# Optimization experiments

Measured on AMD Instinct MI355X. Metric: run time of the kernel, lower is better.

## Reference

```python
import jax, jax.numpy as jnp
from jax import lax
import numpy as np

D_MODEL = 1024
BATCH = 8
SEQ = 4096
DEPTH = 1

HEAD_DIM = 64
BLK = 128
RMS_EPS = 1e-6
NSA_HEADS = 8
NSA_KV_GROUPS = 2
NSA_CMP_LEN = 32
NSA_CMP_STRIDE = 16
NSA_CMP_HIDDEN = 256
NSA_SLC_LEN = 64
NSA_N_SEL = 16
NSA_WINDOW = 512
DIL_CONFIGS = ((128, 1), (512, 4), (2048, 16))
DIL_HEADS_PER_GROUP = 4
DIL_HEADS = DIL_HEADS_PER_GROUP * len(DIL_CONFIGS)
D_FF = ((8 * D_MODEL // 3 + 127) // 128) * 128
Q_NSA = NSA_HEADS * HEAD_DIM
KV_NSA = NSA_KV_GROUPS * HEAD_DIM
GATE_NSA = NSA_HEADS * 3
QKV_DIL = DIL_HEADS * HEAD_DIM
IN_DIM = Q_NSA + 6 * KV_NSA + GATE_NSA + 3 * QKV_DIL + 2 * D_MODEL
DIL_OUT = DIL_HEADS_PER_GROUP * HEAD_DIM


def rms_norm(x, g):
    xf = x.astype(jnp.float32)
    y = xf * lax.rsqrt(jnp.mean(xf * xf, axis=-1, keepdims=True) + RMS_EPS)
    return (y * g.astype(jnp.float32)).astype(x.dtype)


def swiglu(x, w_gate, w_up, w_down):
    return (jax.nn.silu(x @ w_gate) * (x @ w_up)) @ w_down


def alibi_slopes(n):
    return jnp.asarray(2.0 ** (-8.0 * np.arange(1, n + 1) / n), dtype=jnp.float32)


def masked_softmax(s, mask):
    s = jnp.where(mask, s, -jnp.inf)
    m = jnp.max(s, axis=-1, keepdims=True)
    m = jnp.where(jnp.isfinite(m), m, 0.0)
    p = jnp.exp(s - m)
    den = jnp.maximum(jnp.sum(p, axis=-1, keepdims=True), 1e-30)
    return p / den, (m + jnp.log(den))[..., 0]


def banded_attention(q, k, v, n_prev, max_back, step, slopes):
    N, L, H, hd = q.shape
    G = k.shape[2]
    rep = H // G
    nb = L // BLK
    W = (n_prev + 1) * BLK
    qb = q.reshape(N, nb, BLK, G, rep, hd)

    def windows(t):
        tp = jnp.pad(t, ((0, 0), (n_prev * BLK, 0), (0, 0), (0, 0))).reshape(N, nb + n_prev, BLK, G, hd)
        return jnp.concatenate([tp[:, j:j + nb] for j in range(n_prev + 1)], axis=2)

    kw, vw = windows(k), windows(v)
    s = jnp.einsum('nbqgrd,nbkgd->nbgrqk', qb, kw, preferred_element_type=jnp.float32) * hd ** -0.5
    diff = (jnp.arange(BLK)[:, None] + n_prev * BLK) - jnp.arange(W)[None, :]
    key_abs = jnp.arange(nb)[:, None] * BLK - n_prev * BLK + jnp.arange(W)[None, :]
    s = s - slopes.reshape(G, rep)[:, :, None, None] * (diff * step).astype(jnp.float32)
    mask = ((diff >= 0) & (diff <= max_back))[None, None, None, None] & (key_abs >= 0)[None, :, None, None, None, :]
    p, lse = masked_softmax(s, mask)
    o = jnp.einsum('nbgrqk,nbkgd->nbqgrd', p.astype(v.dtype), vw).reshape(N, L, H, hd)
    lse = lse.transpose(0, 1, 4, 2, 3).reshape(N, L, H)
    return o, lse


def nsa_attention(q, k_cmp, v_cmp, k_slc, v_slc, k_win, v_win, gates,
                  pe_k, w_ck1, w_ck2, pe_v, w_cv1, w_cv2):
    B, S, H, hd = q.shape
    G = NSA_KV_GROUPS
    rep = H // G
    scale = hd ** -0.5
    slopes = alibi_slopes(H)
    sl_gr = slopes.reshape(G, rep)
    pos = jnp.arange(S)
    qg = q.reshape(B, S, G, rep, hd)

    n_cmp = (S - NSA_CMP_LEN) // NSA_CMP_STRIDE + 1
    blk_idx = jnp.arange(n_cmp)[:, None] * NSA_CMP_STRIDE + jnp.arange(NSA_CMP_LEN)[None, :]

    def compress(t, pe, w1, w2):
        tb = t[:, blk_idx] + pe[None, None, :, None, :]
        tb = tb.transpose(0, 1, 3, 2, 4).reshape(B, n_cmp, G, NSA_CMP_LEN * hd)
        return jax.nn.gelu(tb @ w1) @ w2

    kc = compress(k_cmp, pe_k, w_ck1, w_ck2)
    vc = compress(v_cmp, pe_v, w_cv1, w_cv2)
    cmp_end = jnp.arange(n_cmp) * NSA_CMP_STRIDE + NSA_CMP_LEN - 1
    dist_c = pos[:, None] - cmp_end[None, :]
    s_c = jnp.einsum('bsgrd,bcgd->bgrsc', qg, kc, preferred_element_type=jnp.float32) * scale
    s_c = s_c - sl_gr[:, :, None, None] * dist_c.astype(jnp.float32)
    p_cmp, _ = masked_softmax(s_c, dist_c >= 0)
    o_cmp = jnp.einsum('bgrsc,bcgd->bsgrd', p_cmp.astype(vc.dtype), vc).reshape(B, S, H, hd)

    n_slc = S // NSA_SLC_LEN
    c_start = jnp.arange(n_cmp) * NSA_CMP_STRIDE
    s_start = jnp.arange(n_slc) * NSA_SLC_LEN
    overlap = jnp.clip(jnp.minimum(c_start[:, None] + NSA_CMP_LEN, s_start[None, :] + NSA_SLC_LEN)
                       - jnp.maximum(c_start[:, None], s_start[None, :]), 0, None).astype(jnp.float32) / NSA_CMP_LEN
    imp = jnp.einsum('bgrsc,cj->bsgj', p_cmp, overlap)
    jb = jnp.arange(n_slc)[None, :]
    own = (pos // NSA_SLC_LEN)[:, None]
    forced = (jb == 0) | (jb == own) | (jb == own - 1)
    valid = jb * NSA_SLC_LEN <= pos[:, None]
    imp = jnp.where(forced[None, :, None, :], jnp.inf, jnp.where(valid[None, :, None, :], imp, -jnp.inf))
    n_sel = min(NSA_N_SEL, n_slc)
    _, sel = lax.top_k(imp, n_sel)

    kb = k_slc.reshape(B, n_slc, NSA_SLC_LEN, G, hd).transpose(0, 3, 1, 2, 4)
    vb = v_slc.reshape(B, n_slc, NSA_SLC_LEN, G, hd).transpose(0, 3, 1, 2, 4)
    nqb = S // BLK
    bi = jnp.arange(B)[:, None, None, None]
    gi = jnp.arange(G)[None, :, None, None]
    n_keys = n_sel * NSA_SLC_LEN

    def slc_block(args):
        qblk, selblk, qpos = args
        idx = selblk.transpose(0, 2, 1, 3)
        kg = kb[bi, gi, idx].reshape(B, G, BLK, n_keys, hd)
        vg = vb[bi, gi, idx].reshape(B, G, BLK, n_keys, hd)
        kpos = (idx[..., None] * NSA_SLC_LEN + jnp.arange(NSA_SLC_LEN)).reshape(B, G, BLK, n_keys)
        dist = qpos[None, None, :, None] - kpos
        s = jnp.einsum('bqgrd,bgqkd->bgrqk', qblk, kg, preferred_element_type=jnp.float32) * scale
        s = s - sl_gr[None, :, :, None, None] * dist[:, :, None].astype(jnp.float32)
        p, _ = masked_softmax(s, (dist >= 0)[:, :, None])
        return jnp.einsum('bgrqk,bgqkd->bqgrd', p.astype(vg.dtype), vg)

    xs = (qg.reshape(B, nqb, BLK, G, rep, hd).swapaxes(0, 1),
          sel.reshape(B, nqb, BLK, G, n_sel).swapaxes(0, 1),
          pos.reshape(nqb, BLK))
    o_slc = lax.map(slc_block, xs).swapaxes(0, 1).reshape(B, S, H, hd)

    o_win, _ = banded_attention(q, k_win, v_win, NSA_WINDOW // BLK, NSA_WINDOW - 1, 1, slopes)

    g = jax.nn.sigmoid(gates)
    return g[..., 0:1] * o_cmp + g[..., 1:2] * o_slc + g[..., 2:3] * o_win


def dilated_attention(q, k, v):
    B, S, _, hd = q.shape
    hpg = DIL_HEADS_PER_GROUP
    slopes = alibi_slopes(DIL_HEADS).reshape(len(DIL_CONFIGS), hpg)
    outs, lses = [], []
    for gidx, (window, dil) in enumerate(DIL_CONFIGS):
        Lp = -(-S // (dil * BLK)) * dil * BLK
        Ls = Lp // dil

        def strided(t):
            t = jnp.pad(t[:, :, gidx * hpg:(gidx + 1) * hpg], ((0, 0), (0, Lp - S), (0, 0), (0, 0)))
            return t.reshape(B, Ls, dil, hpg, hd).transpose(0, 2, 1, 3, 4).reshape(B * dil, Ls, hpg, hd)

        o, lse = banded_attention(strided(q), strided(k), strided(v), 1, window // dil, dil, slopes[gidx])
        outs.append(o.reshape(B, dil, Ls, hpg, hd).transpose(0, 2, 1, 3, 4).reshape(B, Lp, hpg, hd)[:, :S])
        lses.append(lse.reshape(B, dil, Ls, hpg).transpose(0, 2, 1, 3).reshape(B, Lp, hpg)[:, :S])
    w = jax.nn.softmax(jnp.stack(lses), axis=0)
    o = jnp.sum(w[..., None] * jnp.stack(outs).astype(jnp.float32), axis=0)
    return o.astype(q.dtype)


def token_mixer(h, w_in, pe_k, w_ck1, w_ck2, pe_v, w_cv1, w_cv2, w_nsa_o, w_dil_o, w_mix_out):
    B, S, _ = h.shape
    proj = h @ w_in
    sizes = [Q_NSA, 6 * KV_NSA, GATE_NSA, 3 * QKV_DIL, 2 * D_MODEL]
    q_n, kv_n, g_n, qkv_d, merge = jnp.split(proj, np.cumsum(sizes)[:-1].tolist(), axis=-1)
    q_n = q_n.reshape(B, S, NSA_HEADS, HEAD_DIM)
    kv_n = kv_n.reshape(B, S, 6, NSA_KV_GROUPS, HEAD_DIM)
    g_n = g_n.reshape(B, S, NSA_HEADS, 3)
    o_nsa = nsa_attention(q_n, kv_n[:, :, 0], kv_n[:, :, 1], kv_n[:, :, 2], kv_n[:, :, 3],
                          kv_n[:, :, 4], kv_n[:, :, 5], g_n, pe_k, w_ck1, w_ck2, pe_v, w_cv1, w_cv2)
    qkv_d = qkv_d.reshape(B, S, 3, DIL_HEADS, HEAD_DIM)
    o_dil = dilated_attention(qkv_d[:, :, 0], qkv_d[:, :, 1], qkv_d[:, :, 2])
    y_nsa = o_nsa.reshape(B, S, Q_NSA) @ w_nsa_o
    y_dil = o_dil.reshape(B, S, DIL_OUT) @ w_dil_o
    g_a, g_b = jnp.split(merge, 2, axis=-1)
    y = jax.nn.sigmoid(g_a) * y_nsa + jax.nn.sigmoid(g_b) * y_dil
    return y @ w_mix_out


def setup_inputs(seed: int = 0) -> dict:
    key = jax.random.key(seed)
    ks = iter(jax.random.split(key, 32))

    def w(shape, fan_in):
        return jax.random.normal(next(ks), (DEPTH,) + shape, jnp.float32) * fan_in ** -0.5

    def gain():
        return 1.0 + 0.01 * jax.random.normal(next(ks), (DEPTH, D_MODEL), jnp.float32)

    inp = {}
    inp["x"] = jax.random.normal(next(ks), (BATCH, SEQ, D_MODEL), jnp.float32)
    inp["ffn1_pre"] = gain()
    inp["ffn1_post"] = gain()
    inp["ffn1_w_gate"] = w((D_MODEL, D_FF), D_MODEL)
    inp["ffn1_w_up"] = w((D_MODEL, D_FF), D_MODEL)
    inp["ffn1_w_down"] = w((D_FF, D_MODEL), D_FF)
    inp["mix_pre"] = gain()
    inp["mix_post"] = gain()
    inp["w_in"] = w((D_MODEL, IN_DIM), D_MODEL)
    inp["nsa_pe_k"] = 0.1 * jax.random.normal(next(ks), (DEPTH, NSA_CMP_LEN, HEAD_DIM), jnp.float32)
    inp["nsa_w_ck1"] = w((NSA_CMP_LEN * HEAD_DIM, NSA_CMP_HIDDEN), NSA_CMP_LEN * HEAD_DIM)
    inp["nsa_w_ck2"] = w((NSA_CMP_HIDDEN, HEAD_DIM), NSA_CMP_HIDDEN)
    inp["nsa_pe_v"] = 0.1 * jax.random.normal(next(ks), (DEPTH, NSA_CMP_LEN, HEAD_DIM), jnp.float32)
    inp["nsa_w_cv1"] = w((NSA_CMP_LEN * HEAD_DIM, NSA_CMP_HIDDEN), NSA_CMP_LEN * HEAD_DIM)
    inp["nsa_w_cv2"] = w((NSA_CMP_HIDDEN, HEAD_DIM), NSA_CMP_HIDDEN)
    inp["w_nsa_o"] = w((Q_NSA, D_MODEL), Q_NSA)
    inp["w_dil_o"] = w((DIL_OUT, D_MODEL), DIL_OUT)
    inp["w_mix_out"] = w((D_MODEL, D_MODEL), D_MODEL)
    inp["ffn2_pre"] = gain()
    inp["ffn2_post"] = gain()
    inp["ffn2_w_gate"] = w((D_MODEL, D_FF), D_MODEL)
    inp["ffn2_w_up"] = w((D_MODEL, D_FF), D_MODEL)
    inp["ffn2_w_down"] = w((D_FF, D_MODEL), D_FF)
    return inp


def reference(x, ffn1_pre, ffn1_post, ffn1_w_gate, ffn1_w_up, ffn1_w_down,
              mix_pre, mix_post, w_in, nsa_pe_k, nsa_w_ck1, nsa_w_ck2,
              nsa_pe_v, nsa_w_cv1, nsa_w_cv2, w_nsa_o, w_dil_o, w_mix_out,
              ffn2_pre, ffn2_post, ffn2_w_gate, ffn2_w_up, ffn2_w_down):
    for l in range(DEPTH):
        h = rms_norm(x, ffn1_pre[l])
        x = x + 0.5 * rms_norm(swiglu(h, ffn1_w_gate[l], ffn1_w_up[l], ffn1_w_down[l]), ffn1_post[l])
        h = rms_norm(x, mix_pre[l])
# ... rest of the reference not shown
```

## Files before the change

### kernel.hip

```cpp
#include <hip/hip_runtime.h>
#include <hip/hip_cooperative_groups.h>
#include <cstdio>
#include <cstdint>
namespace cg = cooperative_groups;

#define LAS __attribute__((address_space(3)))
typedef unsigned short bf16_t;
typedef short bf16x8 __attribute__((ext_vector_type(8)));
typedef short s16x4 __attribute__((ext_vector_type(4)));
typedef float f32x2 __attribute__((ext_vector_type(2)));
typedef float f32x4 __attribute__((ext_vector_type(4)));
typedef float f32x16 __attribute__((ext_vector_type(16)));
typedef unsigned u32x2 __attribute__((ext_vector_type(2)));
typedef unsigned u32x4 __attribute__((ext_vector_type(4)));

constexpr int BATCH = 8, SEQ = 4096, T = BATCH * SEQ, D = 1024, FF = 2816, NGU = 2 * FF;
constexpr int IN_DIM = 5656;
constexpr int PITCH = 3840;
constexpr int C_QN = 0, C_KV = 512, C_DIL = 1280, C_GN = 3584;
constexpr int NCMP = 255;
constexpr int QGP = 576;
constexpr size_t KVN_OFF = (size_t)T * QGP, DILS_OFF = KVN_OFF + (size_t)12 * T * 64;
constexpr float LOG2E = 1.4426950408889634f;
constexpr float RMS_EPS = 1e-6f;
// ... 169 lines not shown
#pragma unroll
            for (int b = 0; b < 2; ++b)
#pragma unroll
                for (int m = 0; m < 4; ++m)
#pragma unroll
                    for (int n = 0; n < 2; ++n) acc[a][b][m][n] = (f32x4){0.f, 0.f, 0.f, 0.f};
        cur = nxt; cA = nA; cB = nB; ++ui;
        if constexpr (ALIGN_EPI) { if (wr == 1) PG8_BAR; }
    }
    PG8_WAIT_V(0);
    if constexpr (!ALIGN_EPI) { if (wr == 0) PG8_BAR; }
    PG8_BAR;
#undef PG8_SA
#undef PG8_SB
#undef PG8_STAGE
#undef PG8_LDA
#undef PG8_LDB
#undef PG8_MMA
#undef PG8_WAIT_V
#undef PG8_WAIT_L
#undef PG8_BAR
#undef PG8_SCHED
}
}

struct Args { const float* in[23]; float* out; unsigned char* ws; int ph_lo, ph_hi; };

enum { W_GU1 = 0, W_D1, W_GU2, W_D2, W_IN, W_GA, W_GB, W_N, W_DIL, W_MIX, W_CK1, W_CV1, W_CK2, W_CV2, W_NMAT };
struct MatDesc { int K, Nd; size_t wsoff; };
__device__ __forceinline__ MatDesc mat_desc(int m) {
    switch (m) {
        case W_GU1: return {D, NGU, WS_WGU1};
        case W_D1: return {FF, D, WS_WD1};
        case W_GU2: return {D, NGU, WS_WGU2};
        case W_D2: return {FF, D, WS_WD2};
        case W_IN: return {D, PITCH, WS_WIN};
        case W_GA: return {D, D, WS_WGA};
        case W_GB: return {D, D, WS_WGB};
        case W_N: return {512, D, WS_WN};
        case W_DIL: return {256, D, WS_WDIL};
        case W_MIX: return {D, D, WS_WMIX};
        case W_CK1: return {2048, 256, WS_WCK1};
        case W_CV1: return {2048, 256, WS_WCV1};
        case W_CK2: return {256, 64, WS_SELM};
        default: return {256, 64, WS_SELM + 0x8000};
    }
}
__device__ __forceinline__ const float* mat_src(const Args& a, int m, int n, int& ldw) {
    switch (m) {
        case W_GU1: case W_GU2: { ldw = FF; const int c = (n >> 3) * 4 + (n & 3); const int gi = (m == W_GU1) ? 3 : 20; return ((n & 4) ? a.in[gi + 1] : a.in[gi]) + c; }
        case W_D1: ldw = D; return a.in[5] + n;
        case W_D2: ldw = D; return a.in[22] + n;
        case W_IN: { ldw = IN_DIM; int c; if (n < 1280) c = n; else if (n < 3584) c = n + 24; else if (n < 3608) c = n - 3584 + 1280; else return nullptr; return a.in[8] + c; }
        case W_GA: ldw = IN_DIM; return a.in[8] + 3608 + n;
        case W_GB: ldw = IN_DIM; return a.in[8] + 4632 + n;
        case W_N: ldw = D; return a.in[15] + n;
        case W_DIL: ldw = D; return a.in[16] + n;
        case W_MIX: ldw = D; return a.in[17] + n;
        case W_CK1: ldw = 256; return a.in[10] + n;
        case W_CV1: ldw = 256; return a.in[13] + n;
        case W_CK2: ldw = 64; return a.in[11] + n;
        default: ldw = 64; return a.in[14] + n;
    }
}
__device__ __forceinline__ void transpose_item(const Args& a, int m, int item, int lane) {
    const MatDesc md = mat_desc(m);
    const int nblk = md.Nd / 64, kb = item / nblk, nb = item % nblk, k0 = 64 * kb, n0 = 64 * nb;
    int ldw = 0; const float* src = mat_src(a, m, n0 + lane, ldw);
    float v[64];
    if (src) {
        const float* p = src + (size_t)k0 * ldw;
#pragma unroll
        for (int kk = 0; kk < 64; ++kk) v[kk] = p[(size_t)kk * ldw];
    } else {
#pragma unroll
        for (int kk = 0; kk < 64; ++kk) v[kk] = 0.f;
    }
    u32x4* dst = (u32x4*)((bf16_t*)(a.ws + md.wsoff) + (size_t)(n0 + lane) * md.K + k0);
#pragma unroll
    for (int c = 0; c < 8; ++c) { u32x4 o; o.x = pk2(v[8 * c], v[8 * c + 1]); o.y = pk2(v[8 * c + 2], v[8 * c + 3]); o.z = pk2(v[8 * c + 4], v[8 * c + 5]); o.w = pk2(v[8 * c + 6], v[8 * c + 7]); dst[c] = o; }
}

template <bool XIN16, bool XO16>
__device__ __forceinline__ void row_pass(const void* xin_, const bf16_t* y, float scale, const float* gpost, void* xo_, const float* gnext, bf16_t* hout, int gw, int ngw, int lane) {
    const float* xin = (const float*)xin_; const bf16_t* xin16 = (const bf16_t*)xin_; float* xo = (float*)xo_; bf16_t* xo16 = (bf16_t*)xo_;
    f32x4 nv[4]; u32x2 ny[4];
#pragma unroll
    for (int j = 0; j < 4; ++j) { nv[j] = (f32x4){0.f, 0.f, 0.f, 0.f}; ny[j] = (u32x2){0u, 0u}; }
    if (gw < T) {
        if (XIN16) { const u32x2* xr = (const u32x2*)(xin16 + (size_t)gw * D) + lane;
#pragma unroll
            for (int j = 0; j < 4; ++j) { const u32x2 w = xr[64 * j]; nv[j] = (f32x4){bflo(w.x), bfhi(w.x), bflo(w.y), bfhi(w.y)}; } }
        else { const f32x4* xr = (const f32x4*)(xin + (size_t)gw * D) + lane;
#pragma unroll
            for (int j = 0; j < 4; ++j) nv[j] = xr[64 * j]; }
        if (y) { const u32x2* yr = (const u32x2*)(y + (size_t)gw * D) + lane;
#pragma unroll
            for (int j = 0; j < 4; ++j) ny[j] = yr[64 * j]; }
    }
    for (int m = gw; m < T; m += ngw) {
        f32x4 v[4]; u32x2 yw[4];
#pragma unroll
        for (int j = 0; j < 4; ++j) { v[j] = nv[j]; yw[j] = ny[j]; }
        const int mn = m + ngw;
        if (mn < T) {
            if (XIN16) { const u32x2* xr = (const u32x2*)(xin16 + (size_t)mn * D) + lane;
#pragma unroll
                for (int j = 0; j < 4; ++j) { const u32x2 w = xr[64 * j]; nv[j] = (f32x4){bflo(w.x), bfhi(w.x), bflo(w.y), bfhi(w.y)}; } }
            else { const f32x4* xr = (const f32x4*)(xin + (size_t)mn * D) + lane;
#pragma unroll
                for (int j = 0; j < 4; ++j) nv[j] = xr[64 * j]; }
            if (y) { const u32x2* yr = (const u32x2*)(y + (size_t)mn * D) + lane;
#pragma unroll
                for (int j = 0; j < 4; ++j) ny[j] = yr[64 * j]; }
        }
        if (y) {
            f32x4 yv[4]; float s = 0.f;
#pragma unroll
            for (int j = 0; j < 4; ++j) { const u32x2 w = yw[j]; yv[j] = (f32x4){bflo(w.x), bfhi(w.x), bflo(w.y), bfhi(w.y)}; s += (yv[j].x * yv[j].x + yv[j].y * yv[j].y) + (yv[j].z * yv[j].z + yv[j].w * yv[j].w); }
            const float rs = rsqrtf(wave_sum(s) * (1.f / D) + RMS_EPS) * scale;
#pragma unroll
            for (int j = 0; j < 4; ++j) { const f32x4 g = ((const f32x4*)gpost)[lane + 64 * j]; v[j] = v[j] + yv[j] * rs * g; }
            if (XO16) { u32x2* xw = (u32x2*)(xo16 + (size_t)m * D) + lane;
#pragma unroll
                for (int j = 0; j < 4; ++j) { u32x2 w; w.x = pk2(v[j].x, v[j].y); w.y = pk2(v[j].z, v[j].w); xw[64 * j] = w; } }
            else { f32x4* xw = (f32x4*)(xo + (size_t)m * D) + lane;
#pragma unroll
                for (int j = 0; j < 4; ++j) xw[64 * j] = v[j]; }
        }
        if (hout) {
            float s = 0.f;
#pragma unroll
            for (int j = 0; j < 4; ++j) s += (v[j].x * v[j].x + v[j].y * v[j].y) + (v[j].z * v[j].z + v[j].w * v[j].w);
            const float rs = rsqrtf(wave_sum(s) * (1.f / D) + RMS_EPS);
            u32x2* hw = (u32x2*)(hout + (size_t)m * D) + lane;
#pragma unroll
            for (int j = 0; j < 4; ++j) { const f32x4 g = ((const f32x4*)gnext)[lane + 64 * j]; const f32x4 o = v[j] * rs * g; u32x2 w; w.x = pk2(o.x, o.y); w.y = pk2(o.z, o.w); hw[64 * j] = w; }
        }
    }
}

constexpr int KP = 144, VP = 192;
constexpr int KST = 64 * KP, VST = 64 * VP;
constexpr int ATT_K0 = 0, ATT_V0 = 2 * KST;
constexpr int ATT_MISC = ATT_V0 + 2 * VST;
constexpr int ATT_SELL = ATT_MISC + 128;
constexpr int ATT_IMP = 44032;
constexpr int ATT_ACC = 110592;
enum { AT_BAND = 0, AT_CMP = 1, AT_SEL = 2 };
enum { MD_ONLINE = 0, MD_STATS = 1, MD_NORM = 2 };

__device__ __forceinline__ s16x4 tr16(const LAS unsigned char* p) {
    return __builtin_bit_cast(s16x4, __builtin_amdgcn_ds_read_tr16_b64_v4i16((LAS s16x4*)p));
}
__device__ __forceinline__ float xhalf_max(float m) {
    auto rr = __builtin_amdgcn_permlane32_swap(__builtin_bit_cast(unsigned, m), __builtin_bit_cast(unsigned, m), false, false);
    return fmaxf(__builtin_bit_cast(float, rr[0]), __builtin_bit_cast(float, rr[1]));
}

struct AttnWave {
    bf16x8 qf[4];
    f32x16 o[2];
    float kb[16];
    float m, l;
    int iq, i0w;
    int jlo, jhi;
    float c1, sb;
    int j0;
    int max_back;
    unsigned long long mysel;
    float mfin, invl;
    bool started;
};

template <int TYPE, int MODE>
__device__ __forceinline__ void attn_stage(AttnWave& W, const LAS unsigned char* Kl, const LAS unsigned char* Vl, int cur, int lane, LAS float* imp  , bool wave_skip_sel) {
    const int r32 = lane & 31, h = lane >> 5;
    const int jt = 64 * cur;
    {
        bool skip = (jt + 63 < W.jlo) || (jt > W.jhi);
        if (TYPE == AT_SEL) skip = skip || wave_skip_sel;
        if (TYPE == AT_CMP && MODE == MD_NORM) skip = false;
        if (skip) return;
    }
    bool lane_on = true;
    if (TYPE == AT_SEL) lane_on = ((W.mysel >> cur) & 1ull) != 0ull;
    const float ref = (MODE == MD_NORM) ? W.mfin : W.m;
    float base0 = W.sb * (float)(jt - W.j0) - ref;
    if (TYPE == AT_SEL) base0 = lane_on ? base0 : -INFINITY;
    const float base1 = base0 + 32.0f * W.sb;
    f32x16 s0, s1;
#pragma unroll
    for (int r = 0; r < 16; ++r) { s0[r] = W.kb[r] + base0; s1[r] = W.kb[r] + base1; }
    const LAS unsigned char* kp = Kl + r32 * KP + h * 16;
    bf16x8 kf0[4], kf1[4];
#pragma unroll
    for (int ds = 0; ds < 4; ++ds) { kf0[ds] = *(const LAS bf16x8*)(kp + ds * 32); kf1[ds] = *(const LAS bf16x8*)(kp + 32 * KP + ds * 32); }
    __builtin_amdgcn_sched_barrier(0);
#pragma unroll
    for (int ds = 0; ds < 4; ++ds) {
        s0 = __builtin_amdgcn_mfma_f32_32x32x16_bf16(kf0[ds], W.qf[ds], s0, 0, 0, 0);
        s1 = __builtin_amdgcn_mfma_f32_32x32x16_bf16(kf1[ds], W.qf[ds], s1, 0, 0, 0);
    }
    const LAS unsigned char* vp = Vl + (4 * h + ((lane & 15) >> 2)) * VP + (16 * ((lane >> 4) & 1) + 4 * (lane & 3)) * 2;
    s16x4 vlo[4][2], vhi[4][2];
    if (MODE != MD_STATS) {
#pragma unroll
        for (int s4 = 0; s4 < 4; ++s4)
#pragma unroll
            for (int blk = 0; blk < 2; ++blk) { vlo[s4][blk] = tr16(vp + (16 * s4) * VP + blk * 64); vhi[s4][blk] = tr16(vp + (16 * s4 + 8) * VP + blk * 64); }
    }
    __builtin_amdgcn_sched_barrier(0);
    float x0[16], x1[16];
#pragma unroll
    for (int r = 0; r < 16; ++r) { x0[r] = s0[r]; x1[r] = s1[r]; }
    if (TYPE == AT_BAND) {
        const bool interior = (jt + 63 <= W.i0w) && (W.i0w + 31 - jt <= W.max_back);
        if (!interior) {
            const int d = W.iq - jt - 4 * h;
#pragma unroll
            for (int r = 0; r < 16; ++r) { const int cr = (r & 3) + 8 * (r >> 2);
                x0[r] = ((unsigned)(d - cr) <= (unsigned)W.max_back) ? x0[r] : -INFINITY;
                x1[r] = ((unsigned)(d - 32 - cr) <= (unsigned)W.max_back) ? x1[r] : -INFINITY; }
        }
    } else if (TYPE == AT_CMP) {
        int lim = (W.iq - 31) >> 4; lim = lim > NCMP - 1 ? NCMP - 1 : lim; lim -= jt + 4 * h;
#pragma unroll
        for (int r = 0; r < 16; ++r) { const int cr = (r & 3) + 8 * (r >> 2); x0[r] = (cr <= lim) ? x0[r] : -INFINITY; x1[r] = (cr + 32 <= lim) ? x1[r] : -INFINITY; }
    } else {
        if (jt + 63 > W.i0w) {
            const int d = W.iq - jt - 4 * h;
#pragma unroll
            for (int r = 0; r < 16; ++r) { const int cr = (r & 3) + 8 * (r >> 2); x0[r] = (cr <= d) ? x0[r] : -INFINITY; x1[r] = (cr + 32 <= d) ? x1[r] : -INFINITY; }
        }
    }
    float p0[16], p1[16];
    if (MODE != MD_NORM) {
        float ma = fmaxf(fmaxf(x0[0], x0[1]), fmaxf(x0[2], x0[3])), mb = fmaxf(fmaxf(x1[0], x1[1]), fmaxf(x1[2], x1[3]));
#pragma unroll
        for (int r = 4; r < 16; r += 4) { ma = fmaxf(ma, fmaxf(fmaxf(x0[r], x0[r + 1]), fmaxf(x0[r + 2], x0[r + 3]))); mb = fmaxf(mb, fmaxf(fmaxf(x1[r], x1[r + 1]), fmaxf(x1[r + 2], x1[r + 3]))); }
        const float gmx = xhalf_max(fmaxf(ma, mb));
        const bool need = W.started ? (gmx > 60.0f) : (gmx > -INFINITY);
        if (__builtin_amdgcn_ballot_w64(need) != 0ull) {
            const float delta = need ? gmx : 0.f;
            const float f = W.started ? __builtin_amdgcn_exp2f(-delta) : 1.0f;
            W.m += delta; W.started = W.started || need;
            W.l *= f;
#pragma unroll
            for (int r = 0; r < 16; ++r) { x0[r] -= delta; x1[r] -= delta; }
            if (MODE == MD_ONLINE) {
#pragma unroll
                for (int r = 0; r < 16; ++r) { W.o[0][r] *= f; W.o[1][r] *= f; }
            }
        }
        float lsa = 0.f, lsb = 0.f;
#pragma unroll
        for (int r = 0; r < 16; ++r) { p0[r] = __builtin_amdgcn_exp2f(x0[r]); lsa += p0[r]; p1[r] = __builtin_amdgcn_exp2f(x1[r]); lsb += p1[r]; }
        W.l += lsa + lsb;
    } else {
#pragma unroll
        for (int r = 0; r < 16; ++r) { p0[r] = __builtin_amdgcn_exp2f(x0[r]) * W.invl; p1[r] = __builtin_amdgcn_exp2f(x1[r]) * W.invl; }
    }
    if (TYPE == AT_CMP && MODE == MD_NORM) {
#pragma unroll
        for (int hf = 0; hf < 2; ++hf)
#pragma unroll
            for (int i = 0; i < 4; ++i) {
                const float q0 = hf ? p1[4 * i] : p0[4 * i], q1 = hf ? p1[4 * i + 1] : p0[4 * i + 1], q2 = hf ? p1[4 * i + 2] : p0[4 * i + 2], q3 = hf ? p1[4 * i + 3] : p0[4 * i + 3];
                const float Bv = 0.5f * q3;
                const float A = (q0 + q1) + (q2 + Bv);
                const int u = 8 * (2 * cur + hf) + 2 * i + h;
                imp[u] += A;
                asm volatile("" ::: "memory");
                imp[u + 1] += Bv;
                asm volatile("" ::: "memory");
            }
    }
    if (MODE != MD_STATS) {
        bf16x8 pb[4];
#pragma unroll
        for (int s2 = 0; s2 < 2; ++s2) {
            u32x4 w; w.x = pk2(p0[8 * s2 + 0], p0[8 * s2 + 1]); w.y = pk2(p0[8 * s2 + 2], p0[8 * s2 + 3]); w.z = pk2(p0[8 * s2 + 4], p0[8 * s2 + 5]); w.w = pk2(p0[8 * s2 + 6], p0[8 * s2 + 7]);
            pb[s2] = __builtin_bit_cast(bf16x8, w);
            u32x4 z; z.x = pk2(p1[8 * s2 + 0], p1[8 * s2 + 1]); z.y = pk2(p1[8 * s2 + 2], p1[8 * s2 + 3]); z.z = pk2(p1[8 * s2 + 4], p1[8 * s2 + 5]); z.w = pk2(p1[8 * s2 + 6], p1[8 * s2 + 7]);
            pb[2 + s2] = __builtin_bit_cast(bf16x8, z);
        }
#pragma unroll
        for (int s4 = 0; s4 < 4; ++s4) {
#pragma unroll
            for (int blk = 0; blk < 2; ++blk) {
                const s16x4 lo = vlo[s4][blk], hi = vhi[s4][blk];
                const bf16x8 vf = (bf16x8){lo[0], lo[1], lo[2], lo[3], hi[0], hi[1], hi[2], hi[3]};
                W.o[blk] = __builtin_amdgcn_mfma_f32_32x32x16_bf16(vf, pb[s4], W.o[blk], 0, 0, 0);
            }
        }
    }
}

struct AttnUnitDesc {
    const bf16_t* K; const bf16_t* V; long kvstride; int jclamp;
    unsigned long long stmask;
};

template <int TYPE, int MODE>
__device__ __forceinline__ void attn_run(AttnWave& W, const AttnUnitDesc& U, LAS unsigned char* lds, int tid, int lane, LAS float* imp, unsigned long long wavemask) {
    const int srow = tid >> 3, sch = tid & 7;
    unsigned long long rem = U.stmask;
    int cur = 63 - __builtin_clzll(rem); rem &= ~(1ull << cur);
    u32x4 kreg, vreg;
    { int j = 64 * cur + srow; j = j > U.jclamp ? U.jclamp : j; const size_t off = (size_t)j * U.kvstride + sch * 8; kreg = *(const u32x4*)(U.K + off); vreg = *(const u32x4*)(U.V + off); }
    int buf = 0;
    *(LAS u32x4*)(lds + ATT_K0 + srow * KP + sch * 16) = kreg; *(LAS u32x4*)(lds + ATT_V0 + srow * VP + sch * 16) = vreg;
    __syncthreads();
    for (;;) {
        int nxt = -1;
        if (rem) { nxt = 63 - __builtin_clzll(rem); rem &= ~(1ull << nxt);
            int j = 64 * nxt + srow; j = j > U.jclamp ? U.jclamp : j; const size_t off = (size_t)j * U.kvstride + sch * 8; kreg = *(const u32x4*)(U.K + off); vreg = *(const u32x4*)(U.V + off); }
        const bool wskip = (TYPE == AT_SEL) ? (((wavemask >> cur) & 1ull) == 0ull) : false;
        attn_stage<TYPE, MODE>(W, lds + ATT_K0 + buf * KST, lds + ATT_V0 + buf * VST, cur, lane, imp, wskip);
        if (nxt < 0) break;
        *(LAS u32x4*)(lds + ATT_K0 + (buf ^ 1) * KST + srow * KP + sch * 16) = kreg; *(LAS u32x4*)(lds + ATT_V0 + (buf ^ 1) * VST + srow * VP + sch * 16) = vreg;
        __syncthreads();
        buf ^= 1; cur = nxt;
    }
    __syncthreads();
}

__device__ __forceinline__ void attn_init(AttnWave& W, int lane, int i0w, float slope_l2, int dstep) {
#pragma unroll
    for (int r = 0; r < 16; ++r) { W.o[0][r] = 0.f; W.o[1][r] = 0.f; }
    W.m = 0.f; W.l = 0.f; W.mysel = 0ull; W.mfin = 0.f; W.invl = 0.f; W.max_back = 0; W.started = false;
    W.i0w = i0w; W.iq = i0w + (lane & 31); W.c1 = 0.125f * LOG2E; W.sb = slope_l2 * (float)dstep;
#pragma unroll
    for (int r = 0; r < 16; ++r) W.kb[r] = W.sb * (float)((r & 3) + 8 * (r >> 2) + 4 * (lane >> 5));
}
__device__ __forceinline__ void load_q(AttnWave& W, const bf16_t* Qw, long qstride, int lane) {
    const int r32 = lane & 31, h = lane >> 5;
#pragma unroll
    for (int ds = 0; ds < 4; ++ds) {
        const u32x4 w = *(const u32x4*)(Qw + (size_t)r32 * qstride + 16 * ds + 8 * h); const float c = W.c1;
        u32x4 o; o.x = pk2(bflo(w.x) * c, bfhi(w.x) * c); o.y = pk2(bflo(w.y) * c, bfhi(w.y) * c); o.z = pk2(bflo(w.z) * c, bfhi(w.z) * c); o.w = pk2(bflo(w.w) * c, bfhi(w.w) * c);
        W.qf[ds] = __builtin_bit_cast(bf16x8, o);
    }
}

__device__ __forceinline__ float nsa_slope(int head) { return exp2f(-(float)(head + 1)); }
__device__ __forceinline__ void gqa_decode(int u, int& b, int& g, int& qb) {
    const int low6 = u & 63, hi4 = u >> 6, k = hi4 >> 2; b = hi4 >> 1; g = hi4 & 1;
    const int base = (low6 + 32 * (k >> 1)) & 63; qb = (k & 1) ? 63 - base : base;
}

__device__ __forceinline__ void unit_dilated(const Args& a, int id, LAS unsigned char* lds, int tid, int wid, int lane) {
    const int grp = id >> 9, rem = id & 511, b = rem >> 6, hi = (rem >> 4) & 3, sub = rem & 15;
    const int dil = grp == 0 ? 1 : (grp == 1 ? 4 : 16);
    const int r = sub % dil, ublk = sub / dil;
    const bf16_t* proj = (const bf16_t*)(a.ws + WS_BIG) + DILS_OFF + ((size_t)(4 * grp + hi) * T + (size_t)b * SEQ + (size_t)r * (SEQ / dil)) * 64;
    const long stride = 64;
    const int i0w = 256 * ublk + 32 * wid;
    const float slope = exp2f(-8.0f * (float)(4 * grp + hi + 1) / 12.0f);
    AttnWave W; attn_init(W, lane, i0w, slope * LOG2E, dil);
    load_q(W, proj + (size_t)i0w * stride, stride, lane);
    W.jlo = i0w - 128; W.jhi = i0w + 31; W.max_back = 128;
    const int slo = ublk > 0 ? 4 * ublk - 2 : 0, shi = 4 * ublk + 3; W.j0 = 64 * shi;
    AttnUnitDesc U; U.K = proj + (size_t)12 * T * 64; U.V = proj + (size_t)24 * T * 64; U.kvstride = stride; U.jclamp = SEQ / dil - 1;
    U.stmask = ((shi == 63) ? ~0ull : ((2ull << shi) - 1ull)) & ~((1ull << slo) - 1ull);
    attn_run<AT_BAND, MD_ONLINE>(W, U, lds, tid, lane, nullptr, 0ull);
    const float lt = W.l + __shfl_xor(W.l, 32); const float inv = 1.0f / fmaxf(lt, 1e-30f);
    const size_t tok = (size_t)b * SEQ + (size_t)dil * W.iq + r;
    bf16_t* orow = (bf16_t*)(a.ws + WS_Y) + ((size_t)grp * T + tok) * 256 + hi * 64;
    const int h = lane >> 5;
#pragma unroll
    for (int blk = 0; blk < 2; ++blk)
#pragma unroll
        for (int i = 0; i < 4; ++i) { u32x2 w; w.x = pk2(W.o[blk][4 * i] * inv, W.o[blk][4 * i + 1] * inv); w.y = pk2(W.o[blk][4 * i + 2] * inv, W.o[blk][4 * i + 3] * inv);
            *(u32x2*)(orow + 32 * blk + 8 * i + 4 * h) = w; }
    if (h == 0) ((float*)(a.ws + WS_LSE))[((size_t)grp * T + tok) * 4 + hi] = (W.m + __log2f(lt) - W.sb * (float)(W.iq - W.j0)) * 0.6931471805599453f;
}

__device__ __forceinline__ void unit_nsa(const Args& a, int b, int g, int qb, LAS unsigned char* lds, int tid, int wid, int lane) {
    const bf16_t* big = (const bf16_t*)(a.ws + WS_BIG);
    const bf16_t* kvn = big + KVN_OFF + (size_t)b * SEQ * 64;
    const int hl = wid >> 1, head = g * 4 + hl, i0w = 64 * qb + 32 * (wid & 1);
    const float sl2 = nsa_slope(head) * LOG2E;
    LAS float* IMP = (LAS float*)(lds + ATT_IMP);
    for (int i = tid; i < 4 * 64 * 65; i += 512) IMP[i] = 0.f;
    const size_t tok = (size_t)b * SEQ + i0w + (lane & 31);
    const bf16_t* gp = big + tok * QGP + 512 + head * 3;
    const float g0 = sigmoidf_(bflo((unsigned)gp[0])), g1 = sigmoidf_(bflo((unsigned)gp[1])), g2 = sigmoidf_(bflo((unsigned)gp[2]));
    AttnWave W; AttnUnitDesc U;
    LAS u32x2* accl = (LAS u32x2*)(lds + ATT_ACC + wid * 4096) + lane;
    attn_init(W, lane, i0w, sl2, 1);
    load_q(W, big + ((size_t)b * SEQ + i0w) * QGP + head * 64, QGP, lane);
    {
        W.jlo = i0w - 511; W.jhi = i0w + 31; W.max_back = 511;
        const int slo = qb >= 8 ? qb - 8 : 0; W.j0 = 64 * qb;
        U.K = kvn + (size_t)(8 + g) * T * 64; U.V = kvn + (size_t)(10 + g) * T * 64; U.kvstride = 64; U.jclamp = SEQ - 1;
        U.stmask = ((qb == 63) ? ~0ull : ((2ull << qb) - 1ull)) & ~((1ull << slo) - 1ull);
        attn_run<AT_BAND, MD_ONLINE>(W, U, lds, tid, lane, nullptr, 0ull);
        const float lt = W.l + __shfl_xor(W.l, 32); const float sc = g2 / fmaxf(lt, 1e-30f);
#pragma unroll
        for (int blk = 0; blk < 2; ++blk)
#pragma unroll
            for (int i = 0; i < 4; ++i) { u32x2 w; w.x = pk2(W.o[blk][4 * i] * sc, W.o[blk][4 * i + 1] * sc); w.y = pk2(W.o[blk][4 * i + 2] * sc, W.o[blk][4 * i + 3] * sc); accl[(blk * 4 + i) * 64] = w; }
    }
    attn_init(W, lane, i0w, sl2, 16);
    {
        W.jlo = 0; W.jhi = i0w >> 4;
        const int cmax = 4 * qb + 2, shi = cmax >> 6; W.j0 = 64 * shi;
        U.K = (const bf16_t*)(a.ws + WS_KC) + (size_t)(b * 2 + g) * 256 * 64; U.V = (const bf16_t*)(a.ws + WS_VC) + (size_t)(b * 2 + g) * 256 * 64; U.kvstride = 64; U.jclamp = NCMP - 1;
        U.stmask = (2ull << shi) - 1ull;
        LAS float* impw = IMP + ((size_t)hl * 64 + 32 * (wid & 1) + (lane & 31)) * 65;
        attn_run<AT_CMP, MD_STATS>(W, U, lds, tid, lane, impw, 0ull);
        const float lt = W.l + __shfl_xor(W.l, 32);
        W.mfin = W.m; W.invl = 1.0f / fmaxf(lt, 1e-30f);
        attn_run<AT_CMP, MD_NORM>(W, U, lds, tid, lane, impw, 0ull);
#pragma unroll
        for (int blk = 0; blk < 2; ++blk)
#pragma unroll
            for (int i = 0; i < 4; ++i) { const u32x2 p = accl[(blk * 4 + i) * 64]; u32x2 w;
                w.x = pk2(bflo(p.x) + W.o[blk][4 * i] * g0, bfhi(p.x) + W.o[blk][4 * i + 1] * g0); w.y = pk2(bflo(p.y) + W.o[blk][4 * i + 2] * g0, bfhi(p.y) + W.o[blk][4 * i + 3] * g0); accl[(blk * 4 + i) * 64] = w; }
    }
    LAS unsigned long long* SELL = (LAS unsigned long long*)(lds + ATT_SELL);
    for (int qq = 8 * wid; qq < 8 * wid + 8; ++qq) {
        float val = ((IMP[(0 * 64 + qq) * 65 + lane] + IMP[(1 * 64 + qq) * 65 + lane]) + IMP[(2 * 64 + qq) * 65 + lane]) + IMP[(3 * 64 + qq) * 65 + lane];
        const int own = qb, j = lane;
        const bool forced = (j == 0) || (j == own) || (j == own - 1);
        const bool valid = j <= own;
        val = forced ? INFINITY : (valid ? val : -INFINITY);
        int rank = 0;
#pragma unroll
        for (int jj = 0; jj < 64; ++jj) { const float o = __builtin_bit_cast(float, __builtin_amdgcn_readlane(__builtin_bit_cast(int, val), jj)); rank += (o > val || (o == val && jj < j)) ? 1 : 0; }
        const unsigned long long msk = __ballot(rank < 16);
        if (lane == 0) SELL[qq] = msk;
    }
    __syncthreads();
    attn_init(W, lane, i0w, sl2, 1);
    {
        W.jlo = 0; W.jhi = i0w + 31; W.j0 = 64 * qb;
        W.mysel = SELL[32 * (wid & 1) + (lane & 31)];
        unsigned lo = (unsigned)W.mysel, hi = (unsigned)(W.mysel >> 32);
#pragma unroll
        for (int o = 1; o < 64; o <<= 1) { lo |= __shfl_xor(lo, o); hi |= __shfl_xor(hi, o); }
        const unsigned long long wm = ((unsigned long long)hi << 32) | lo;
        unsigned long long um = 0ull;
#pragma unroll
        for (int q = 0; q < 64; ++q) um |= SELL[q];
        const unsigned long long causal = (qb == 63) ? ~0ull : ((2ull << qb) - 1ull);
        um &= causal; um |= 1ull;
        U.K = kvn + (size_t)(4 + g) * T * 64; U.V = kvn + (size_t)(6 + g) * T * 64; U.kvstride = 64; U.jclamp = SEQ - 1; U.stmask = um;
        attn_run<AT_SEL, MD_ONLINE>(W, U, lds, tid, lane, nullptr, wm);
        const float lt = W.l + __shfl_xor(W.l, 32); const float sc = g1 / fmaxf(lt, 1e-30f);
        bf16_t* orow = (bf16_t*)(a.ws + WS_ONSA) + tok * 512 + head * 64;
        const int h = lane >> 5;
#pragma unroll
        for (int blk = 0; blk < 2; ++blk)
#pragma unroll
            for (int i = 0; i < 4; ++i) { const u32x2 p = accl[(blk * 4 + i) * 64]; u32x2 w;
                w.x = pk2(bflo(p.x) + W.o[blk][4 * i] * sc, bfhi(p.x) + W.o[blk][4 * i + 1] * sc); w.y = pk2(bflo(p.y) + W.o[blk][4 * i + 2] * sc, bfhi(p.y) + W.o[blk][4 * i + 3] * sc);
                *(u32x2*)(orow + 32 * blk + 8 * i + 4 * h) = w; }
    }
}

constexpr int LDS_BIAS = 131072;
__device__ __forceinline__ void unit_compress_full(const Args& a, int id, LAS unsigned char* lds, int tid_in) {
    const int which = id >> 4, b = (id >> 1) & 7, g = id & 1;
    LAS float* bias = (LAS float*)(lds + LDS_BIAS);
    int tid = tid_in; asm volatile("" : "+v"(tid));
    if (tid < 256) bias[tid] = ((const float*)(a.ws + WS_BIASP + 0x10000))[which * 256 + tid];
    __syncthreads();
    bf16_t* CH = (bf16_t*)(a.ws + WS_CH) + (size_t)id * 65536;
    {
        int K = 2048; asm volatile("" : "+s"(K));
        pg8::Gemm gm{(const bf16_t*)(a.ws + WS_BIG), (const bf16_t*)(a.ws + (which ? WS_WCV1 : WS_WCK1)), K, 16 * 64, 128, 2048};
        int one = 1; asm volatile("" : "+s"(one));
        pg8::OneUnit S{(KVN_OFF + ((size_t)(which * 2 + g) * T + (size_t)b * SEQ) * 64) * 2, one};
        pg8::Epi<pg8::EP_STORE> E{CH, 256, nullptr, nullptr, nullptr};
        pg8::gemm_phase<pg8::Epi<pg8::EP_STORE>, pg8::OneUnit, true>(lds, gm, S, E);
    }
    __threadfence();
    __syncthreads();
    tid = tid_in; asm volatile("" : "+v"(tid));
    {
        const int lane = tid & 63, wv = tid >> 6, fr = lane & 15, fq = lane >> 4;
        const bf16_t* w2t = (const bf16_t*)(a.ws + WS_SELM + (which ? 0x8000 : 0));
        f32x4 acc[2][4];
#pragma unroll
        for (int rt = 0; rt < 2; ++rt)
#pragma unroll
            for (int ct = 0; ct < 4; ++ct) acc[rt][ct] = (f32x4){0.f, 0.f, 0.f, 0.f};
        for (int ks = 0; ks < 8; ++ks) {
            const int k0 = 32 * ks + 8 * fq;
            const f32x4 b0 = *(const LAS f32x4*)(bias + k0), b1 = *(const LAS f32x4*)(bias + k0 + 4);
            bf16x8 af[2], bfr[4];
#pragma unroll
            for (int rt = 0; rt < 2; ++rt) {
                const u32x4 hv = *(const u32x4*)(CH + (size_t)(32 * wv + 16 * rt + fr) * 256 + k0);
                float hx[8] = {bflo(hv.x) + b0.x, bfhi(hv.x) + b0.y, bflo(hv.y) + b0.z, bfhi(hv.y) + b0.w, bflo(hv.z) + b1.x, bfhi(hv.z) + b1.y, bflo(hv.w) + b1.z, bfhi(hv.w) + b1.w};
#pragma unroll
                for (int e = 0; e < 8; ++e) { const float x = hx[e]; const float z = 0.7978845608028654f * (x + 0.044715f * x * x * x); hx[e] = x * sigmoidf_(2.0f * z); }
                u32x4 w; w.x = pk2(hx[0], hx[1]); w.y = pk2(hx[2], hx[3]); w.z = pk2(hx[4], hx[5]); w.w = pk2(hx[6], hx[7]);
                af[rt] = __builtin_bit_cast(bf16x8, w);
            }
#pragma unroll
            for (int ct = 0; ct < 4; ++ct) bfr[ct] = *(const bf16x8*)(w2t + (size_t)(16 * ct + fr) * 256 + k0);
#pragma unroll
            for (int rt = 0; rt < 2; ++rt)
#pragma unroll
                for (int ct = 0; ct < 4; ++ct) acc[rt][ct] = __builtin_amdgcn_mfma_f32_16x16x32_bf16(bfr[ct], af[rt], acc[rt][ct], 0, 0, 0);
        }
        bf16_t* obase = (bf16_t*)(a.ws + (which ? WS_VC : WS_KC)) + (size_t)(b * 2 + g) * 256 * 64;
#pragma unroll
        for (int rt = 0; rt < 2; ++rt) { const int c = 32 * wv + 16 * rt + fr;
            if (c < NCMP) {
#pragma unroll
                for (int ct = 0; ct < 4; ++ct) { u32x2 w; w.x = pk2(acc[rt][ct][0], acc[rt][ct][1]); w.y = pk2(acc[rt][ct][2], acc[rt][ct][3]); *(u32x2*)(obase + (size_t)c * 64 + 16 * ct + 4 * fq) = w; }
            } }
    }
    __syncthreads();
}

__device__ __forceinline__ void dil_combine(const Args& a, int gtid, int ngt) {
    const bf16_t* odg = (const bf16_t*)(a.ws + WS_Y); const float* lse = (const float*)(a.ws + WS_LSE); bf16_t* od = (bf16_t*)(a.ws + WS_ODIL);
    for (size_t it = gtid; it < (size_t)T * 32; it += ngt) {
        const size_t tok = it >> 5; const int c8 = (int)(it & 31), hi = c8 >> 3;
        const float l0 = lse[tok * 4 + hi], l1 = lse[((size_t)T + tok) * 4 + hi], l2 = lse[((size_t)2 * T + tok) * 4 + hi];
        const float mx = fmaxf(l0, fmaxf(l1, l2));
        float w0 = __expf(l0 - mx), w1 = __expf(l1 - mx), w2 = __expf(l2 - mx); const float inv = 1.0f / (w0 + w1 + w2); w0 *= inv; w1 *= inv; w2 *= inv;
        const u32x4 p0 = *(const u32x4*)(odg + tok * 256 + c8 * 8), p1 = *(const u32x4*)(odg + ((size_t)T + tok) * 256 + c8 * 8), p2 = *(const u32x4*)(odg + ((size_t)2 * T + tok) * 256 + c8 * 8);
        u32x4 o;
        o.x = pk2(w0 * bflo(p0.x) + w1 * bflo(p1.x) + w2 * bflo(p2.x), w0 * bfhi(p0.x) + w1 * bfhi(p1.x) + w2 * bfhi(p2.x));
        o.y = pk2(w0 * bflo(p0.y) + w1 * bflo(p1.y) + w2 * bflo(p2.y), w0 * bfhi(p0.y) + w1 * bfhi(p1.y) + w2 * bfhi(p2.y));
        o.z = pk2(w0 * bflo(p0.z) + w1 * bflo(p1.z) + w2 * bflo(p2.z), w0 * bfhi(p0.z) + w1 * bfhi(p1.z) + w2 * bfhi(p2.z));
        o.w = pk2(w0 * bflo(p0.w) + w1 * bflo(p1.w) + w2 * bflo(p2.w), w0 * bfhi(p0.w) + w1 * bfhi(p1.w) + w2 * bfhi(p2.w));
        *(u32x4*)(od + tok * 256 + c8 * 8) = o;
    }
}


#define XB_TMO      128
#define XB_XCNT(j)  (256  + 64 * (j))
#define XB_XSUB(j)  (1280 + 64 * (j))
#define XB_XGEN(j)  (2304 + 64 * (j))
#define XB_TOP      3328
#define XB_TOPGEN   3392
#define XCD_BAR_WORDS 3456
#define XB_SPIN_CAP (1u << 18)
__device__ __forceinline__ unsigned xb_ld(unsigned* p)              { return __hip_atomic_load(p, __ATOMIC_RELAXED, __HIP_MEMORY_SCOPE_AGENT); }
__device__ __forceinline__ unsigned xb_add(unsigned* p, unsigned v) { return __hip_atomic_fetch_add(p, v, __ATOMIC_RELAXED, __HIP_MEMORY_SCOPE_AGENT); }
__device__ __forceinline__ unsigned xb_xcc_id() { return (unsigned)__builtin_amdgcn_s_getreg((3 << 11) | 20) & 0xFu; }
#define XB_SPIN(cond, bar) do { unsigned _sp = 0; while (cond) { __builtin_amdgcn_s_sleep(1); \
    if ((++_sp & 255u) == 0u) { if (xb_ld(&(bar)[XB_TMO])) break; if (_sp > XB_SPIN_CAP) { atomicAdd(&(bar)[XB_TMO], 1u); break; } } } } while (0)
struct XcdBarrier { unsigned* bar; unsigned x; volatile LAS unsigned* st; };
__device__ __forceinline__ XcdBarrier xcd_barrier_post(unsigned* bar, volatile LAS unsigned* st) {
    XcdBarrier b; b.bar = bar; b.x = xb_xcc_id(); b.st = st;
    if (threadIdx.x == 0) (void)xb_add(&bar[XB_XCNT(b.x)], 1u);
    return b;
}
__device__ __forceinline__ void xcd_barrier_complete(unsigned* bar, unsigned x, unsigned& nloc, unsigned& nx) {
    const unsigned G = gridDim.x * gridDim.y * gridDim.z;
    unsigned sum, cnt, mine, sp = 0u;
    for (;;) {
        sum = 0u; cnt = 0u; mine = 0u;
#pragma unroll
        for (unsigned j = 0; j < 16; ++j) { const unsigned c = xb_ld(&bar[XB_XCNT(j)]); sum += c; cnt += (c > 0u) ? 1u : 0u; mine = (j == x) ? c : mine; }
        if (sum == G) break;
        __builtin_amdgcn_s_sleep(1);
        if ((++sp & 255u) == 0u) { if (xb_ld(&bar[XB_TMO])) break; if (sp > XB_SPIN_CAP) { atomicAdd(&bar[XB_TMO], 1u); break; } }
    }
    nloc = mine > 0u ? mine : 1u; nx = cnt > 0u ? cnt : 1u;
}
__device__ __forceinline__ void xcd_barrier(const XcdBarrier& b) {
    asm volatile("s_waitcnt vmcnt(0)" ::: "memory");
    __syncthreads();
    if (threadIdx.x == 0) {
        unsigned* bar = b.bar;
        __builtin_amdgcn_s_waitcnt(0);
        unsigned nloc = b.st[0], nx = b.st[1];
        if (nloc == 0u) { xcd_barrier_complete(bar, b.x, nloc, nx); b.st[0] = nloc; b.st[1] = nx; }
        const unsigned old = xb_add(&bar[XB_XSUB(b.x)], 1u);
        const unsigned gen = old / nloc;
        if (old + 1u == (gen + 1u) * nloc) {
            __builtin_amdgcn_fence(__ATOMIC_RELEASE, "agent");
            asm volatile("s_waitcnt vmcnt(0)" ::: "memory");
            const unsigned og = xb_add(&bar[XB_TOP], 1u);
            const unsigned tg = og / nx;
            if (og + 1u == (tg + 1u) * nx) xb_add(&bar[XB_TOPGEN], 1u);
            else XB_SPIN(xb_ld(&bar[XB_TOPGEN]) == tg, bar);
            __builtin_amdgcn_fence(__ATOMIC_ACQUIRE, "agent");
            xb_add(&bar[XB_XGEN(b.x)], 1u);
            asm volatile("s_waitcnt vmcnt(0)" ::: "memory");
        } else {
            XB_SPIN(xb_ld(&bar[XB_XGEN(b.x)]) == gen, bar);
            __builtin_amdgcn_fence(__ATOMIC_ACQUIRE, "agent");
            asm volatile("s_waitcnt vmcnt(0)" ::: "memory");
        }
    }
    __syncthreads();
}

constexpr int NPHASE = 13;
constexpr int LDS_BYTES = 147456;
template <int MODE>
__device__ __forceinline__ void run_gemm(LAS unsigned char* lds, const bf16_t* A, const bf16_t* Bt, int N, int K, bf16_t* O, int ldc, const bf16_t* P1, const bf16_t* P2) {
    asm volatile("" : "+s"(K));
    pg8::Gemm g{A, Bt, K, K, pg8::BK * 2, K};
    pg8::StaticOrder S; S.init(T, N, (int)gridDim.x, (int)blockIdx.x, K);
    pg8::Epi<MODE> E{O, ldc, P1, P2, nullptr};
    pg8::gemm_phase<pg8::Epi<MODE>, pg8::StaticOrder, true>(lds, g, S, E);
}

__global__ void __launch_bounds__(512, 2) mk_fwd(Args a) {
    extern __shared__ __attribute__((aligned(16))) unsigned char lds_raw[];
    LAS unsigned char* lds = (LAS unsigned char*)lds_raw;
    const int G = gridDim.x, bid = blockIdx.x;
#define IDS() int tid = threadIdx.x; asm volatile("" : "+v"(tid)); const int lane = tid & 63, wid = __builtin_amdgcn_readfirstlane(tid >> 6); const int gw = bid * 8 + wid, ngw = G * 8; (void)gw; (void)ngw; (void)lane

    unsigned char* ws = a.ws;
    bf16_t* H = (bf16_t*)(ws + WS_H); bf16_t* Y = (bf16_t*)(ws + WS_Y); bf16_t* BIG = (bf16_t*)(ws + WS_BIG);
    cg::grid_group grid = cg::this_grid();
    if (a.ph_lo < 0) grid.sync();
    volatile LAS unsigned* MISCW = (volatile LAS unsigned*)(lds + LDS_BYTES - 64);
    if (threadIdx.x < 4) MISCW[threadIdx.x] = 0u;
    __syncthreads();
    XcdBarrier bar; bar.bar = (unsigned*)ws; bar.x = 0; bar.st = MISCW;
    if (a.ph_hi - a.ph_lo > 1) bar = xcd_barrier_post((unsigned*)ws, MISCW);
#ifndef PHASE_MASK
#define PHASE_MASK 0xFFFFF
#endif
#define IN(k) ((((PHASE_MASK) >> (k)) & 1) && a.ph_lo <= (k) && (k) < a.ph_hi)
#ifndef REPEAT_MASK
#define REPEAT_MASK 0
#endif
#define REP(k) for (int rep_ = 0; rep_ < ((((REPEAT_MASK) >> (k)) & 1) ? 2 : 1); ++rep_)
#define SEAM(k) do { if (IN(k) && IN((k) + 1)) xcd_barrier(bar); } while (0)

    if (IN(0)) REP(0) {
        IDS();
        int base = 0;
        for (int m = 0; m < W_NMAT; ++m) {
            const MatDesc md = mat_desc(m); const int nit = (md.K / 64) * (md.Nd / 64);
            int first = (gw - base % ngw + ngw) % ngw;
            for (int it = first; it < nit; it += ngw) transpose_item(a, m, it, lane);
            base += nit;
        }
        for (int t = gw; t < 64; t += ngw) {
            const int which = t >> 5, ch = t & 31; const float* pe = a.in[which ? 12 : 9]; const float* w1 = a.in[which ? 13 : 10];
            float s[4] = {0.f, 0.f, 0.f, 0.f};
            for (int k = 64 * ch; k < 64 * ch + 64; ++k) { const float p = pe[k];
#pragma unroll
                for (int j = 0; j < 4; ++j) s[j] += p * w1[(size_t)k * 256 + lane + 64 * j]; }
#pragma unroll
            for (int j = 0; j < 4; ++j) ((float*)(ws + WS_BIASP))[(size_t)t * 256 + lane + 64 * j] = s[j];
        }
        row_pass<false, false>(a.in[0], nullptr, 0.f, nullptr, nullptr, a.in[1], H, gw, ngw, lane);
    }
    SEAM(0);
#ifndef EXTRA_SYNC
#define EXTRA_SYNC 0
#endif
    for (int es_ = 0; es_ < EXTRA_SYNC; ++es_) xcd_barrier(bar);
    if (IN(1)) REP(1) run_gemm<pg8::EP_SWIGLU>(lds, H, (const bf16_t*)(ws + WS_WGU1), NGU, D, BIG, FF, nullptr, nullptr);
    SEAM(1);
    if (IN(2)) REP(2) run_gemm<pg8::EP_STORE>(lds, BIG, (const bf16_t*)(ws + WS_WD1), D, FF, Y, D, nullptr, nullptr);
    SEAM(2);
    if (IN(3)) REP(3) { IDS(); row_pass<false, true>(a.in[0], Y, 0.5f, a.in[2], a.out, a.in[6], H, gw, ngw, lane);
        if (bid == 0) { const float* bp = (const float*)(ws + WS_BIASP) + (size_t)(tid >> 8) * 32 * 256 + (tid & 255); float sbias = 0.f;
            for (int c = 0; c < 32; ++c) sbias += bp[c * 256];
            ((float*)(ws + WS_BIASP + 0x10000))[tid] = sbias; } }
    SEAM(3);
// ... 72 lines not shown
```

Before: 2.168 ms.

## Split dilated attention units across two heads with 128-query blocks

Each dilated-attention work unit now covers two heads with 128 queries each, instead of one head with 256 queries. Waves 0-3 handle one head and waves 4-7 the other. K/V tiles for both heads are staged into LDS together through a generalized attn_run that takes NH head slabs. Each unit now scans 4 key stages instead of 6, so less redundant band overlap is loaded per query. The cost is twice the LDS footprint and K/V registers per stage, and this may collide with existing LDS offsets (ATT_K0/ATT_V0 are no longer used).

```diff
diff --git a/kernel.hip b/kernel.hip
--- a/kernel.hip
+++ b/kernel.hip
@@ -495,24 +495,31 @@
     unsigned long long stmask;
 };
 
-template <int TYPE, int MODE>
-__device__ __forceinline__ void attn_run(AttnWave& W, const AttnUnitDesc& U, LAS unsigned char* lds, int tid, int lane, LAS float* imp, unsigned long long wavemask) {
+template <int TYPE, int MODE, int NH = 1>
+__device__ __forceinline__ void attn_run(AttnWave& W, const AttnUnitDesc& U, LAS unsigned char* lds, int tid, int lane, LAS float* imp, unsigned long long wavemask, int hsel = 0, size_t hstride = 0) {
     const int srow = tid >> 3, sch = tid & 7;
+    constexpr int V0 = 2 * NH * KST;
     unsigned long long rem = U.stmask;
     int cur = 63 - __builtin_clzll(rem); rem &= ~(1ull << cur);
-    u32x4 kreg, vreg;
-    { int j = 64 * cur + srow; j = j > U.jclamp ? U.jclamp : j; const size_t off = (size_t)j * U.kvstride + sch * 8; kreg = *(const u32x4*)(U.K + off); vreg = *(const u32x4*)(U.V + off); }
+    u32x4 kreg[NH], vreg[NH];
+    { int j = 64 * cur + srow; j = j > U.jclamp ? U.jclamp : j; const size_t off = (size_t)j * U.kvstride + sch * 8;
+#pragma unroll
+      for (int hs = 0; hs < NH; ++hs) { kreg[hs] = *(const u32x4*)(U.K + off + hs * hstride); vreg[hs] = *(const u32x4*)(U.V + off + hs * hstride); } }
     int buf = 0;
-    *(LAS u32x4*)(lds + ATT_K0 + srow * KP + sch * 16) = kreg; *(LAS u32x4*)(lds + ATT_V0 + srow * VP + sch * 16) = vreg;
+#pragma unroll
+    for (int hs = 0; hs < NH; ++hs) { *(LAS u32x4*)(lds + hs * KST + srow * KP + sch * 16) = kreg[hs]; *(LAS u32x4*)(lds + V0 + hs * VST + srow * VP + sch * 16) = vreg[hs]; }
     __syncthreads();
     for (;;) {
         int nxt = -1;
         if (rem) { nxt = 63 - __builtin_clzll(rem); rem &= ~(1ull << nxt);
-            int j = 64 * nxt + srow; j = j > U.jclamp ? U.jclamp : j; const size_t off = (size_t)j * U.kvstride + sch * 8; kreg = *(const u32x4*)(U.K + off); vreg = *(const u32x4*)(U.V + off); }
+            int j = 64 * nxt + srow; j = j > U.jclamp ? U.jclamp : j; const size_t off = (size_t)j * U.kvstride + sch * 8;
+#pragma unroll
+            for (int hs = 0; hs < NH; ++hs) { kreg[hs] = *(const u32x4*)(U.K + off + hs * hstride); vreg[hs] = *(const u32x4*)(U.V + off + hs * hstride); } }
         const bool wskip = (TYPE == AT_SEL) ? (((wavemask >> cur) & 1ull) == 0ull) : false;
-        attn_stage<TYPE, MODE>(W, lds + ATT_K0 + buf * KST, lds + ATT_V0 + buf * VST, cur, lane, imp, wskip);
+        attn_stage<TYPE, MODE>(W, lds + (buf * NH + hsel) * KST, lds + V0 + (buf * NH + hsel) * VST, cur, lane, imp, wskip);
         if (nxt < 0) break;
-        *(LAS u32x4*)(lds + ATT_K0 + (buf ^ 1) * KST + srow * KP + sch * 16) = kreg; *(LAS u32x4*)(lds + ATT_V0 + (buf ^ 1) * VST + srow * VP + sch * 16) = vreg;
+#pragma unroll
+        for (int hs = 0; hs < NH; ++hs) { *(LAS u32x4*)(lds + ((buf ^ 1) * NH + hs) * KST + srow * KP + sch * 16) = kreg[hs]; *(LAS u32x4*)(lds + V0 + ((buf ^ 1) * NH + hs) * VST + srow * VP + sch * 16) = vreg[hs]; }
         __syncthreads();
         buf ^= 1; cur = nxt;
     }
@@ -544,20 +551,20 @@
 }
 
 __device__ __forceinline__ void unit_dilated(const Args& a, int id, LAS unsigned char* lds, int tid, int wid, int lane) {
-    const int grp = id >> 9, rem = id & 511, b = rem >> 6, hi = (rem >> 4) & 3, sub = rem & 15;
+    const int grp = id >> 9, rem = id & 511, b = rem >> 6, hp = (rem >> 5) & 1, sub = rem & 31;
     const int dil = grp == 0 ? 1 : (grp == 1 ? 4 : 16);
     const int r = sub % dil, ublk = sub / dil;
-    const bf16_t* proj = (const bf16_t*)(a.ws + WS_BIG) + DILS_OFF + ((size_t)(4 * grp + hi) * T + (size_t)b * SEQ + (size_t)r * (SEQ / dil)) * 64;
-    const long stride = 64;
-    const int i0w = 256 * ublk + 32 * wid;
+    const int hsel = wid >> 2, hi = 2 * hp + hsel;
+    const bf16_t* slab0 = (const bf16_t*)(a.ws + WS_BIG) + DILS_OFF + ((size_t)(4 * grp + 2 * hp) * T + (size_t)b * SEQ + (size_t)r * (SEQ / dil)) * 64;
+    const int i0w = 128 * ublk + 32 * (wid & 3);
     const float slope = exp2f(-8.0f * (float)(4 * grp + hi + 1) / 12.0f);
     AttnWave W; attn_init(W, lane, i0w, slope * LOG2E, dil);
-    load_q(W, proj + (size_t)i0w * stride, stride, lane);
+    load_q(W, slab0 + (size_t)hsel * T * 64 + (size_t)i0w * 64, 64, lane);
     W.jlo = i0w - 128; W.jhi = i0w + 31; W.max_back = 128;
-    const int slo = ublk > 0 ? 4 * ublk - 2 : 0, shi = 4 * ublk + 3; W.j0 = 64 * shi;
-    AttnUnitDesc U; U.K = proj + (size_t)12 * T * 64; U.V = proj + (size_t)24 * T * 64; U.kvstride = stride; U.jclamp = SEQ / dil - 1;
+    const int slo = ublk > 0 ? 2 * ublk - 2 : 0, shi = 2 * ublk + 1; W.j0 = 64 * shi;
+    AttnUnitDesc U; U.K = slab0 + (size_t)12 * T * 64; U.V = slab0 + (size_t)24 * T * 64; U.kvstride = 64; U.jclamp = SEQ / dil - 1;
     U.stmask = ((shi == 63) ? ~0ull : ((2ull << shi) - 1ull)) & ~((1ull << slo) - 1ull);
-    attn_run<AT_BAND, MD_ONLINE>(W, U, lds, tid, lane, nullptr, 0ull);
+    attn_run<AT_BAND, MD_ONLINE, 2>(W, U, lds, tid, lane, nullptr, 0ull, hsel, (size_t)T * 64);
     const float lt = W.l + __shfl_xor(W.l, 32); const float inv = 1.0f / fmaxf(lt, 1e-30f);
     const size_t tok = (size_t)b * SEQ + (size_t)dil * W.iq + r;
     bf16_t* orow = (bf16_t*)(a.ws + WS_Y) + ((size_t)grp * T + tok) * 256 + hi * 64;
```

Measured after the change: 2.142 ms. About the same (-1.2%).
